# Kernel optimization log

Hardware: AMD Instinct MI355X
Metric: run time of the kernel (lower is better)

The kernel has to match this reference:

```python
"""One inference step of a hybrid diffusion / flow-matching backbone (4 interleaved layers).

Layer pattern: layer l uses token mixer (l mod 2): even layers = bidirectional gated linear
attention (GLA, chunked, low-rank data-dependent decay), odd layers = grouped-query softmax
attention with QK-norm and 2-D axial rotary positions on latent tokens. Each layer is a single
adaLN-modulated pre-RMSNorm sub-layer whose branch carries a SiLU gate path (Mamba-block style).
Context tokens are an un-noised prefix of the same trunk: modulated by c_ctx, they read only context.
Latent tokens read context through cached context keys/values (attention layers) and by starting
each directional scan from that direction's final context state (GLA layers).

Inputs:
  x_prompt  (BATCH, SEQ, D_MODEL)            context tokens of new requests (group i)
  x_sample  (DEC_BATCH, DEC_SEQ, D_MODEL)    noisy latent tokens, grid of width GRID_W (group ii)
  state_gla (DEC_BATCH, N_GLA, 2, GLA_HEADS, GLA_DK, GLA_DV)   final context scan states [fwd, bwd]
  cache_k   (DEC_BATCH, N_ATT, PAST_LEN, ATT_KV_HEADS, HEAD_DIM) context keys (QK-normed, no rotary)
  cache_v   (DEC_BATCH, N_ATT, PAST_LEN, ATT_KV_HEADS, HEAD_DIM) context values
  c         (DEC_BATCH, D_MODEL)             conditioning vector of each denoising request
  c_ctx     (D_MODEL,)                       learned constant conditioning of context tokens
  + weights.
Output tuple (y_prompt, y_sample, state_gla_new, cache_k_new, cache_v_new):
  y_prompt      (BATCH, SEQ, D_MODEL)
  y_sample      (DEC_BATCH, DEC_SEQ, D_MODEL)
  state_gla_new (BATCH, N_GLA, 2, GLA_HEADS, GLA_DK, GLA_DV)
  cache_k_new   (BATCH, N_ATT, SEQ, ATT_KV_HEADS, HEAD_DIM)
  cache_v_new   (BATCH, N_ATT, SEQ, ATT_KV_HEADS, HEAD_DIM)
"""
import jax, jax.numpy as jnp
from jax import lax

D_MODEL = 1024
BATCH = 16
SEQ = 256
DEPTH = 4
DEC_BATCH = 4
DEC_SEQ = 1024
PAST_LEN = 256

GRID_W = 64
N_MIXERS = 2
N_GLA = (DEPTH + 1) // 2
N_ATT = DEPTH // 2
GLA_HEADS = 4
GLA_DK = D_MODEL // 2 // GLA_HEADS
GLA_DV = D_MODEL // GLA_HEADS
GLA_RANK = 16
GLA_TAU = 16.0
GLA_CHUNK = 64
GLA_QD = GLA_HEADS * GLA_DK
GLA_VD = GLA_HEADS * GLA_DV
GLA_IN = 2 * GLA_QD + 2 * GLA_VD
HEAD_DIM = 128
ATT_HEADS = D_MODEL // HEAD_DIM
ATT_KV_HEADS = ATT_HEADS // 4
ATT_QD = ATT_HEADS * HEAD_DIM
ATT_KD = ATT_KV_HEADS * HEAD_DIM
ATT_IN = 2 * ATT_QD + 2 * ATT_KD
Q_BLOCK = 128
ROPE_THETA = 10000.0
EPS = 1e-6


def rms_norm(x, g):
    xf = x.astype(jnp.float32)
    y = xf * lax.rsqrt(jnp.mean(xf * xf, axis=-1, keepdims=True) + EPS)
    return (y * g.astype(jnp.float32)).astype(x.dtype)


def rope_2d(x):
    T = x.shape[1]
    rows = T // GRID_W
    row = jnp.repeat(jnp.arange(rows), GRID_W)
    col = jnp.tile(jnp.arange(GRID_W), rows)
    half = HEAD_DIM // 2
    nf = half // 2
    freqs = ROPE_THETA ** (-jnp.arange(nf, dtype=jnp.float32) / nf)

    def rot(seg, pos):
        ang = pos.astype(jnp.float32)[:, None] * freqs[None, :]
        cos = jnp.cos(ang)[None, :, None, :]
        sin = jnp.sin(ang)[None, :, None, :]
        a, b = seg[..., :nf], seg[..., nf:]
        return jnp.concatenate([a * cos - b * sin, b * cos + a * sin], axis=-1)

    xf = x.astype(jnp.float32)
    out = jnp.concatenate([rot(xf[..., :half], row), rot(xf[..., half:], col)], axis=-1)
    return out.astype(x.dtype)


def to_chunks(a):
    B, T, H, d = a.shape
    return a.reshape(B, T // GLA_CHUNK, GLA_CHUNK, H, d).transpose(1, 0, 3, 2, 4)


def gla_chunked(q, k, v, logg, s0):
    B, T, H, _ = q.shape
    qc, kc, vc, gc = (to_chunks(a.astype(jnp.float32)) for a in (q, k, v, logg))
    mask = jnp.tril(jnp.ones((GLA_CHUNK, GLA_CHUNK), dtype=bool))

    def step(S, inp):
        qi, ki, vi, gi = inp
        b = jnp.cumsum(gi, axis=2)
        b_last = b[:, :, -1:, :]
        qe = qi * jnp.exp(b)
        ke = ki * jnp.exp(-b)
        a = jnp.where(mask, jnp.einsum("bhtk,bhsk->bhts", qe, ke), 0.0)
        o = jnp.einsum("bhts,bhsv->bhtv", a, vi) + jnp.einsum("bhtk,bhkv->bhtv", qe, S)
        S = jnp.exp(b_last[:, :, 0, :])[..., None] * S + jnp.einsum(
            "bhsk,bhsv->bhkv", ki * jnp.exp(b_last - b), vi)
        return S, o

    S, o = lax.scan(step, s0.astype(jnp.float32), (qc, kc, vc, gc))
    o = o.transpose(1, 0, 3, 2, 4).reshape(B, T, H, -1)
    return o, S


def gla_mixer(h, w_in, wa1, wa2, ba, onorm, w_out, s0):
    B, T, _ = h.shape
    proj = h @ w_in
    q, k, v, gate = jnp.split(proj, [GLA_QD, 2 * GLA_QD, 2 * GLA_QD + GLA_VD], axis=-1)
    q = q.reshape(B, T, GLA_HEADS, GLA_DK) * (GLA_DK ** -0.5)
    k = k.reshape(B, T, GLA_HEADS, GLA_DK)
    v = v.reshape(B, T, GLA_HEADS, GLA_DV)

    def decay(d):
        z = ((h @ wa1[d]) @ wa2[d] + ba[d]).astype(jnp.float32)
        return (jax.nn.log_sigmoid(z) / GLA_TAU).reshape(B, T, GLA_HEADS, GLA_DK)

    flip = lambda a: a[:, ::-1]
    o_f, s_f = gla_chunked(q, k, v, decay(0), s0[:, 0])
    o_b, s_b = gla_chunked(flip(q), flip(k), flip(v), flip(decay(1)), s0[:, 1])
    o = rms_norm(o_f + flip(o_b), onorm).reshape(B, T, GLA_VD).astype(h.dtype)
    y = (o * jax.nn.silu(gate)) @ w_out
    return y, jnp.stack([s_f, s_b], axis=1).astype(h.dtype)


def attn_project(h, w_in, qn, kn):
    B, T, _ = h.shape
    proj = h @ w_in
    q, k, v, gate = jnp.split(proj, [ATT_QD, ATT_QD + ATT_KD, ATT_QD + 2 * ATT_KD], axis=-1)
    q = rms_norm(q.reshape(B, T, ATT_HEADS, HEAD_DIM), qn)
    k = rms_norm(k.reshape(B, T, ATT_KV_HEADS, HEAD_DIM), kn)
    v = v.reshape(B, T, ATT_KV_HEADS, HEAD_DIM)
    return q, k, v, gate


def attend_blocks(q, keys, vals):
    B, T = q.shape[0], q.shape[1]
    G = ATT_HEADS // ATT_KV_HEADS
    nb = T // Q_BLOCK
    qb = q.reshape(B, nb, Q_BLOCK, ATT_KV_HEADS, G, HEAD_DIM).transpose(1, 0, 2, 3, 4, 5)
    scale = HEAD_DIM ** -0.5

    def one(qblk):
        s = jnp.einsum("bqhgd,bkhd->bhgqk", qblk, keys).astype(jnp.float32) * scale
        p = jax.nn.softmax(s, axis=-1).astype(vals.dtype)
        return jnp.einsum("bhgqk,bkhd->bqhgd", p, vals)

    o = lax.map(one, qb)
    return o.transpose(1, 0, 2, 3, 4, 5).reshape(B, T, ATT_QD)


def split_mod(mod):
    return jnp.split(mod, 3, axis=-1)


def setup_inputs(seed: int = 0) -> dict:
    key = jax.random.key(seed)
    ks = jax.random.split(key, 24)
    f32 = jnp.float32
    nrm = lambda k, shape, s: jax.random.normal(k, shape, f32) * s
    return {
        "x_prompt": nrm(ks[0], (BATCH, SEQ, D_MODEL), 1.0),
        "x_sample": nrm(ks[1], (DEC_BATCH, DEC_SEQ, D_MODEL), 1.0),
        "state_gla": nrm(ks[2], (DEC_BATCH, N_GLA, 2, GLA_HEADS, GLA_DK, GLA_DV), 1.0),
        "cache_k": nrm(ks[3], (DEC_BATCH, N_ATT, PAST_LEN, ATT_KV_HEADS, HEAD_DIM), 1.0),
        "cache_v": nrm(ks[4], (DEC_BATCH, N_ATT, PAST_LEN, ATT_KV_HEADS, HEAD_DIM), 1.0),
        "c": nrm(ks[5], (DEC_BATCH, D_MODEL), 1.0),
        "c_ctx": nrm(ks[6], (D_MODEL,), 1.0),
        "norm_g": 1.0 + nrm(ks[7], (DEPTH, D_MODEL), 0.1),
        "w_ada": nrm(ks[8], (DEPTH, D_MODEL, 3 * D_MODEL), 0.5 * D_MODEL ** -0.5),
        "b_ada": nrm(ks[9], (DEPTH, 3 * D_MODEL), 0.02),
        "gla_w_in": nrm(ks[10], (N_GLA, D_MODEL, GLA_IN), D_MODEL ** -0.5),
        "gla_wa1": nrm(ks[11], (N_GLA, 2, D_MODEL, GLA_RANK), D_MODEL ** -0.5),
        "gla_wa2": nrm(ks[12], (N_GLA, 2, GLA_RANK, GLA_QD), GLA_RANK ** -0.5),
        "gla_ba": nrm(ks[13], (N_GLA, 2, GLA_QD), 0.1),
        "gla_onorm": 1.0 + nrm(ks[14], (N_GLA, GLA_DV), 0.1),
        "gla_w_out": nrm(ks[15], (N_GLA, GLA_VD, D_MODEL), GLA_VD ** -0.5),
        "att_w_in": nrm(ks[16], (N_ATT, D_MODEL, ATT_IN), D_MODEL ** -0.5),
        "att_qnorm": 1.0 + nrm(ks[17], (N_ATT, HEAD_DIM), 0.1),
        "att_knorm": 1.0 + nrm(ks[18], (N_ATT, HEAD_DIM), 0.1),
        "att_w_out": nrm(ks[19], (N_ATT, ATT_QD, D_MODEL), ATT_QD ** -0.5),
    }


def reference(x_prompt, x_sample, state_gla, cache_k, cache_v, c, c_ctx, norm_g, w_ada, b_ada,
              gla_w_in, gla_wa1, gla_wa2, gla_ba, gla_onorm, gla_w_out,
              att_w_in, att_qnorm, att_knorm, att_w_out):
    xp, xs = x_prompt, x_sample
    Bp = xp.shape[0]
    gla_states, ctx_keys, ctx_vals = [], [], []
    for l in range(DEPTH):
        i = l // N_MIXERS
        mod_p = (jax.nn.silu(c_ctx) @ w_ada[l] + b_ada[l])[None, None, :]
        mod_s = (jax.nn.silu(c) @ w_ada[l] + b_ada[l])[:, None, :]
        sh_p, sc_p, gt_p = split_mod(mod_p)
        sh_s, sc_s, gt_s = split_mod(mod_s)
        hp = rms_norm(xp, norm_g[l]) * (1.0 + sc_p) + sh_p
        hs = rms_norm(xs, norm_g[l]) * (1.0 + sc_s) + sh_s
        if l % N_MIXERS == 0:
            s_zero = jnp.zeros((Bp, 2, GLA_HEADS, GLA_DK, GLA_DV), xp.dtype)
            out_p, st = gla_mixer(hp, gla_w_in[i], gla_wa1[i], gla_wa2[i], gla_ba[i],
                                  gla_onorm[i], gla_w_out[i], s_zero)
            out_s, _ = gla_mixer(hs, gla_w_in[i], gla_wa1[i], gla_wa2[i], gla_ba[i],
                                 gla_onorm[i], gla_w_out[i], state_gla[:, i])
            gla_states.append(st)
        else:
            qp, kp, vp, gp = attn_project(hp, att_w_in[i], att_qnorm[i], att_knorm[i])
            out_p = (attend_blocks(qp, kp, vp) * jax.nn.silu(gp)) @ att_w_out[i]
            ctx_keys.append(kp)
            ctx_vals.append(vp)
            qs, ks_, vs, gs = attn_project(hs, att_w_in[i], att_qnorm[i], att_knorm[i])
            qs = rope_2d(qs)
            ks_ = rope_2d(ks_)
            keys = jnp.concatenate([ks_, cache_k[:, i].astype(ks_.dtype)], axis=1)
            vals = jnp.concatenate([vs, cache_v[:, i].astype(vs.dtype)], axis=1)
            out_s = (attend_blocks(qs, keys, vals) * jax.nn.silu(gs)) @ att_w_out[i]
        xp = xp + gt_p * out_p
        xs = xs + gt_s * out_s
    state_gla_new = jnp.stack(gla_states, axis=1)
    cache_k_new = jnp.stack(ctx_keys, axis=1)
    cache_v_new = jnp.stack(ctx_vals, axis=1)
    return (xp, xs, state_gla_new, cache_k_new, cache_v_new)
```

## Files before the change

kernel.hip:

```cpp
#include <hip/hip_runtime.h>
#include <hip/hip_cooperative_groups.h>
#include <stdint.h>
#include <stdio.h>
namespace cg = cooperative_groups;

typedef unsigned short bfr;
using bf16x8 = __attribute__((ext_vector_type(8))) short;
using bf16x4 = __attribute__((ext_vector_type(4))) short;
using f32x16 = __attribute__((ext_vector_type(16))) float;
using f32x4 = __attribute__((ext_vector_type(4))) float;
#define DI __device__ __forceinline__
#define MFMA32(a, b, c) __builtin_amdgcn_mfma_f32_32x32x16_bf16((a), (b), (c), 0, 0, 0)

constexpr int NTOK = 8192;
constexpr int DM = 1024;
constexpr int NPT = 4096;
constexpr float EPSN = 1e-6f;
constexpr int GLA_NPAD = 3200;
constexpr int ATT_N = 2560;

constexpr size_t OFF_WT_GLA_IN = 0;
constexpr size_t OFF_WT_GLA_OUT = OFF_WT_GLA_IN + 2ull * GLA_NPAD * 1024 * 2;
constexpr size_t OFF_WT_ATT_IN = OFF_WT_GLA_OUT + 2ull * 1024 * 1024 * 2;
constexpr size_t OFF_WT_ATT_OUT = OFF_WT_ATT_IN + 2ull * ATT_N * 1024 * 2;
// ... 104 lines not shown
  const float* w = p.in[I_WADA] + (size_t)l * 1024 * 3072 + n0 + cn;
  float a0 = 0, a1 = 0, a2 = 0, a3 = 0, a4 = 0;
#pragma unroll 8
  for (int kk = 0; kk < 128; ++kk) {
    int k = kg * 128 + kk;
    float wv = w[(size_t)k * 3072];
    a0 += sil[k] * wv; a1 += sil[1024 + k] * wv; a2 += sil[2048 + k] * wv; a3 += sil[3072 + k] * wv; a4 += sil[4096 + k] * wv;
  }
  red[(kg * 5 + 0) * 32 + cn] = a0; red[(kg * 5 + 1) * 32 + cn] = a1; red[(kg * 5 + 2) * 32 + cn] = a2;
  red[(kg * 5 + 3) * 32 + cn] = a3; red[(kg * 5 + 4) * 32 + cn] = a4;
  __syncthreads();
  if (tid < 160) {
    int r = tid >> 5;
    float s = p.in[I_BADA][l * 3072 + n0 + cn];
#pragma unroll
    for (int g = 0; g < 8; ++g) s += red[(g * 5 + r) * 32 + cn];
    ((float*)(p.ws + OFF_MOD))[(l * 5 + r) * 3072 + n0 + cn] = s;
  }
  __syncthreads();
}

DI void phase0(const Params& p, unsigned char* smem) {
  constexpr int U_MOD = 384;
  constexpr int U_GIN = 2 * 16 * 48;
  constexpr int U_GA1 = 2 * 2 * 16;
  constexpr int U_GZ = 2;
  constexpr int U_GOUT = 2 * 16 * 16;
  constexpr int U_AIN = 2 * 16 * 40;
  constexpr int U_AOUT = 2 * 16 * 16;
  constexpr int U_ROPE = 1;
  constexpr int U_CK = 64;
  constexpr int U_CV = 4 * 2 * 16;
  constexpr int U_TOTAL = U_MOD + U_GIN + U_GA1 + U_GZ + U_GOUT + U_AIN + U_AOUT + U_ROPE + U_CK + U_CV;
  bfr* wt_gin = (bfr*)(p.ws + OFF_WT_GLA_IN);
  bfr* wt_gout = (bfr*)(p.ws + OFF_WT_GLA_OUT);
  bfr* wt_ain = (bfr*)(p.ws + OFF_WT_ATT_IN);
  bfr* wt_aout = (bfr*)(p.ws + OFF_WT_ATT_OUT);
  const int tid = threadIdx.x;
  for (int unit = blockIdx.x; unit < U_TOTAL; unit += gridDim.x) {
    int u = unit;
    if (u < U_MOD) { mod_unit(p, u, smem); continue; }
    u -= U_MOD;
    if (u < U_GIN) {
      int i = u / 768, r = u % 768, kt = r / 48, nt = r % 48;
      transpose_tile(p.in[I_GWIN] + (size_t)i * 1024 * 3072, 3072, kt * 64, nt * 64, 64,
                     wt_gin + (size_t)i * GLA_NPAD * 1024, 1024, smem);
      continue;
    }
    u -= U_GIN;
    if (u < U_GA1) {
      int id = u / 16, kt = u % 16;
      int i = id >> 1, d = id & 1;
      transpose_tile(p.in[I_GWA1] + (size_t)id * 1024 * 16, 16, kt * 64, 0, 16,
                     wt_gin + ((size_t)i * GLA_NPAD + 3072 + d * 16) * 1024, 1024, smem);
      continue;
    }
    u -= U_GA1;
    if (u < U_GZ) {
      uint4* z = (uint4*)(wt_gin + ((size_t)u * GLA_NPAD + 3104) * 1024);
      for (int e = tid; e < 96 * 1024 / 8; e += 256) z[e] = make_uint4(0, 0, 0, 0);
      continue;
    }
    u -= U_GZ;
    if (u < U_GOUT) {
      int i = u / 256, r = u % 256, kt = r / 16, nt = r % 16;
      transpose_tile(p.in[I_GWOUT] + (size_t)i * 1024 * 1024, 1024, kt * 64, nt * 64, 64,
                     wt_gout + (size_t)i * 1024 * 1024, 1024, smem);
      continue;
    }
    u -= U_GOUT;
    if (u < U_AIN) {
      int i = u / 640, r = u % 640, kt = r / 40, nt = r % 40;
      transpose_tile(p.in[I_AWIN] + (size_t)i * 1024 * ATT_N, ATT_N, kt * 64, nt * 64, 64,
                     wt_ain + (size_t)i * ATT_N * 1024, 1024, smem);
      continue;
    }
    u -= U_AIN;
    if (u < U_AOUT) {
      int i = u / 256, r = u % 256, kt = r / 16, nt = r % 16;
      transpose_tile(p.in[I_AWOUT] + (size_t)i * 1024 * 1024, 1024, kt * 64, nt * 64, 64,
                     wt_aout + (size_t)i * 1024 * 1024, 1024, smem);
      continue;
    }
    u -= U_AOUT;
    if (u < U_ROPE) {
      float* rc = (float*)(p.ws + OFF_ROPE);
      float* rs = rc + 64 * 32;
      for (int e = tid; e < 2048; e += 256) {
        int pos = e >> 5, f = e & 31;
        float fr = powf(10000.0f, -(float)f / 32.0f);
        float ang = (float)pos * fr;
        rc[e] = cosf(ang);
        rs[e] = sinf(ang);
      }
      continue;
    }
    u -= U_ROPE;
    if (u < U_CK) {
      bfr* ks = (bfr*)(p.ws + OFF_KS);
      for (int e = tid; e < 2048; e += 256) {
        size_t idx = (size_t)u * 8192 + (size_t)e * 4;
        int c = idx & 255, t = (idx >> 8) & 255, i = (idx >> 16) & 1, b = (int)(idx >> 17);
        float4 v = *(const float4*)(p.in[I_CK] + idx);
        uint2 o = make_uint2(pack2(v.x, v.y), pack2(v.z, v.w));
        *(uint2*)(ks + ((size_t)(i * 4 + b) * 1280 + 1024 + t) * 256 + c) = o;
      }
      continue;
    }
    u -= U_CK;
    {
      int bi = u / 16, r = u % 16, kt = r / 4, nt = r % 4;
      int b = bi >> 1, i = bi & 1;
      transpose_tile(p.in[I_CV] + (size_t)bi * 256 * 256, 256, kt * 64, nt * 64, 64,
                     (bfr*)(p.ws + OFF_VST) + (size_t)(i * 4 + b) * 256 * 1280 + 1024, 1280, smem);
    }
  }
}

DI void phase_norm(const Params& p, int l) {
  const int lane = threadIdx.x & 63;
  const int gw = blockIdx.x * 4 + (threadIdx.x >> 6), nw = gridDim.x * 4;
  const float* g = p.in[I_NORMG] + l * DM;
  const float* mod = (const float*)(p.ws + OFF_MOD) + (size_t)l * 5 * 3072;
  bfr* h = (bfr*)(p.ws + OFF_H);
  for (int row = gw; row < NTOK; row += nw) {
    const float* x = xrow_ptr(p, l, row);
    float4 v[4];
    float ss = 0.f;
#pragma unroll
    for (int j = 0; j < 4; ++j) {
      v[j] = *(const float4*)(x + lane * 4 + 256 * j);
      ss += v[j].x * v[j].x + v[j].y * v[j].y + v[j].z * v[j].z + v[j].w * v[j].w;
    }
    ss = wave_sum(ss);
    const float rstd = rsqrtf(ss * (1.f / 1024.f) + EPSN);
    const float* mr = mod + modrow(row) * 3072;
#pragma unroll
    for (int j = 0; j < 4; ++j) {
      int c = lane * 4 + 256 * j;
      float4 gg = *(const float4*)(g + c);
      float4 sh = *(const float4*)(mr + c);
      float4 sc = *(const float4*)(mr + 1024 + c);
      float o0 = v[j].x * rstd * gg.x * (1.f + sc.x) + sh.x;
      float o1 = v[j].y * rstd * gg.y * (1.f + sc.y) + sh.y;
      float o2 = v[j].z * rstd * gg.z * (1.f + sc.z) + sh.z;
      float o3 = v[j].w * rstd * gg.w * (1.f + sc.w) + sh.w;
      *(uint2*)(h + (size_t)row * DM + c) = make_uint2(pack2(o0, o1), pack2(o2, o3));
    }
  }
}

DI void gemm_core(const bfr* __restrict__ A, const bfr* __restrict__ Bt, int K, int m0, int n0, unsigned char* smem,
                  f32x16 (&acc)[2][2]) {
  bfr* sA = (bfr*)smem;
  bfr* sB = sA + 2 * 128 * 72;
  const int tid = threadIdx.x, lane = tid & 63, w = tid >> 6, wm = w >> 1, wn = w & 1, r = lane & 31, hh = lane >> 5;
  const int lrow = tid >> 3, lch = (tid & 7) * 8;
  const bfr* gA = A + (size_t)(m0 + lrow) * K + lch;
  const bfr* gB = Bt + (size_t)(n0 + lrow) * K + lch;
#pragma unroll
  for (int a = 0; a < 2; ++a)
#pragma unroll
    for (int b = 0; b < 2; ++b)
#pragma unroll
      for (int i = 0; i < 16; ++i) acc[a][b][i] = 0.f;
  uint4 ra[4], rb[4];
#pragma unroll
  for (int j = 0; j < 4; ++j) {
    ra[j] = *(const uint4*)(gA + (size_t)(32 * j) * K);
    rb[j] = *(const uint4*)(gB + (size_t)(32 * j) * K);
  }
#pragma unroll
  for (int j = 0; j < 4; ++j) {
    *(uint4*)(sA + (lrow + 32 * j) * 72 + lch) = ra[j];
    *(uint4*)(sB + (lrow + 32 * j) * 72 + lch) = rb[j];
  }
  __syncthreads();
  const int KT = K >> 6;
  for (int kt = 0; kt < KT; ++kt) {
    const int cur = kt & 1;
    if (kt + 1 < KT) {
#pragma unroll
      for (int j = 0; j < 4; ++j) {
        ra[j] = *(const uint4*)(gA + (size_t)(32 * j) * K + (kt + 1) * 64);
        rb[j] = *(const uint4*)(gB + (size_t)(32 * j) * K + (kt + 1) * 64);
      }
    }
    const bfr* cA = sA + cur * 128 * 72;
    const bfr* cB = sB + cur * 128 * 72;
#pragma unroll
    for (int kk = 0; kk < 4; ++kk) {
      bf16x8 a[2], b[2];
#pragma unroll
      for (int mb = 0; mb < 2; ++mb) a[mb] = *(const bf16x8*)(cA + (64 * wm + 32 * mb + r) * 72 + 16 * kk + 8 * hh);
#pragma unroll
      for (int nb = 0; nb < 2; ++nb) b[nb] = *(const bf16x8*)(cB + (64 * wn + 32 * nb + r) * 72 + 16 * kk + 8 * hh);
#pragma unroll
      for (int mb = 0; mb < 2; ++mb)
#pragma unroll
        for (int nb = 0; nb < 2; ++nb) acc[mb][nb] = MFMA32(a[mb], b[nb], acc[mb][nb]);
    }
    if (kt + 1 < KT) {
      bfr* nA = sA + (cur ^ 1) * 128 * 72;
      bfr* nB = sB + (cur ^ 1) * 128 * 72;
#pragma unroll
      for (int j = 0; j < 4; ++j) {
        *(uint4*)(nA + (lrow + 32 * j) * 72 + lch) = ra[j];
        *(uint4*)(nB + (lrow + 32 * j) * 72 + lch) = rb[j];
      }
    }
    __syncthreads();
  }
}
DI void stage_acc(const f32x16 (&acc)[2][2], float* sC) {
  const int lane = threadIdx.x & 63, w = threadIdx.x >> 6, wm = w >> 1, wn = w & 1, r = lane & 31, hh = lane >> 5;
#pragma unroll
  for (int mb = 0; mb < 2; ++mb)
#pragma unroll
    for (int nb = 0; nb < 2; ++nb)
#pragma unroll
      for (int i = 0; i < 16; ++i) sC[(64 * wm + 32 * mb + crow(i, hh)) * 132 + 64 * wn + 32 * nb + r] = acc[mb][nb][i];
}
DI void stage_acc_t(const f32x16 (&acc)[2][2], float* sC) {
  const int lane = threadIdx.x & 63, w = threadIdx.x >> 6, wm = w >> 1, wn = w & 1, r = lane & 31, hh = lane >> 5;
#pragma unroll
  for (int mb = 0; mb < 2; ++mb)
#pragma unroll
    for (int nb = 0; nb < 2; ++nb)
#pragma unroll
      for (int g = 0; g < 4; ++g) {
        float4 v = make_float4(acc[mb][nb][4 * g], acc[mb][nb][4 * g + 1], acc[mb][nb][4 * g + 2], acc[mb][nb][4 * g + 3]);
        *(float4*)(sC + (64 * wn + 32 * nb + r) * 132 + 64 * wm + 32 * mb + 8 * g + 4 * hh) = v;
      }
}

struct TileIter {
  int lt, step, nl, mbase, mmask, mshift;
  DI TileIter(int NT) {
    const int nblk = gridDim.x, bid = blockIdx.x;
    if ((nblk & 7) == 0) { mbase = (bid & 7) * 8; lt = bid >> 3; step = nblk >> 3; nl = 8 * NT; mmask = 7; mshift = 3; }
    else { mbase = 0; lt = bid; step = nblk; nl = 64 * NT; mmask = 63; mshift = 6; }
  }
  DI bool valid() const { return lt < nl; }
  DI int mt() const { return mbase + (lt & mmask); }
  DI int nt() const { return lt >> mshift; }
  DI void next() { lt += step; }
};

DI void phase_gla_in(const Params& p, int gi, unsigned char* smem) {
  const bfr* A = (const bfr*)(p.ws + OFF_H);
  const bfr* Bt = (const bfr*)(p.ws + OFF_WT_GLA_IN) + (size_t)gi * GLA_NPAD * 1024;
  bfr* gq = (bfr*)(p.ws + OFF_PROJ + PJ_GQ);
  bfr* gk = (bfr*)(p.ws + OFF_PROJ + PJ_GK);
  bfr* gg = (bfr*)(p.ws + OFF_PROJ + PJ_GG);
  bfr* gvt = (bfr*)(p.ws + OFF_PROJ + PJ_GVT);
  float* tb = (float*)(p.ws + OFF_TBUF);
  float* sC = (float*)smem;
  const int tid = threadIdx.x;
  constexpr int NT = 25, MT = 64;
  for (TileIter ti(NT); ti.valid(); ti.next()) {
    const int mt = ti.mt(), nt = ti.nt(), m0 = mt * 128, n0 = nt * 128;
    f32x16 acc[2][2];
    gemm_core(A, Bt, 1024, m0, n0, smem, acc);
    if (nt >= 8 && nt < 16) {
      stage_acc_t(acc, sC);
      __syncthreads();
#pragma unroll 4
      for (int it = 0; it < 16; ++it) {
        int idx = it * 256 + tid, col = idx >> 5, r4 = (idx & 31) * 4;
        float4 v = *(const float4*)(sC + col * 132 + r4);
        *(uint2*)(gvt + (size_t)((nt - 8) * 128 + col) * NTOK + m0 + r4) = make_uint2(pack2(v.x, v.y), pack2(v.z, v.w));
      }
    } else {
      stage_acc(acc, sC);
      __syncthreads();
#pragma unroll 4
      for (int it = 0; it < 16; ++it) {
        int idx = it * 256 + tid, row = idx >> 5, c4 = (idx & 31) * 4;
        float4 v = *(const float4*)(sC + row * 132 + c4);
        size_t grow = m0 + row;
        if (nt < 4) {
          const float s = 0.08838834764831845f;
          *(uint2*)(gq + grow * 512 + n0 + c4) = make_uint2(pack2(v.x * s, v.y * s), pack2(v.z * s, v.w * s));
        } else if (nt < 8) {
          *(uint2*)(gk + grow * 512 + (n0 - 512) + c4) = make_uint2(pack2(v.x, v.y), pack2(v.z, v.w));
        } else if (nt < 24) {
          *(uint2*)(gg + grow * 1024 + (n0 - 2048) + c4) =
              make_uint2(pack2(siluf(v.x), siluf(v.y)), pack2(siluf(v.z), siluf(v.w)));
        } else {
          if (c4 < 32) *(float4*)(tb + grow * 32 + c4) = v;
        }
      }
    }
    __syncthreads();
  }
}

DI void phase_gla_prep(const Params& p, int gi, unsigned char* smem) {
  const bfr* gq = (const bfr*)(p.ws + OFF_PROJ + PJ_GQ);
  const bfr* gk = (const bfr*)(p.ws + OFF_PROJ + PJ_GK);
  const float* tb = (const float*)(p.ws + OFF_TBUF);
  bfr* qe_o = (bfr*)(p.ws + OFF_QE);
  bfr* kdt_o = (bfr*)(p.ws + OFF_KDT);
  bfr* a_o = (bfr*)(p.ws + OFF_ABUF);
  float* el_o = (float*)(p.ws + OFF_ELAST);
  bfr* sQ = (bfr*)smem;
  bfr* sK = sQ + 64 * 136;
  float* tl = (float*)(sK + 64 * 136);
  float* tot = tl + 64 * 16;
  const int tid = threadIdx.x, lane = tid & 63, w = tid >> 6, r = lane & 31, hh = lane >> 5;
  const int dk = tid & 127, half = tid >> 7;
  for (int u = blockIdx.x; u < 1024; u += gridDim.x) {
    const int d = u >> 9, cgi = (u >> 2) & 127, hd = u & 3;
    const int token0 = cgi * 64;
    {
      int s = tid >> 2, j4 = (tid & 3) * 4;
      *(float4*)(tl + s * 16 + j4) = *(const float4*)(tb + (size_t)(token0 + s) * 32 + d * 16 + j4);
    }
#pragma unroll
    for (int j = 0; j < 4; ++j) {
      int id = j * 256 + tid, row = id >> 4, ch = (id & 15) * 8;
      *(uint4*)(sQ + row * 136 + ch) = *(const uint4*)(gq + (size_t)(token0 + row) * 512 + hd * 128 + ch);
      *(uint4*)(sK + row * 136 + ch) = *(const uint4*)(gk + (size_t)(token0 + row) * 512 + hd * 128 + ch);
    }
    float w2[16];
    const float* wa2 = p.in[I_GWA2] + (size_t)(gi * 2 + d) * 16 * 512 + hd * 128 + dk;
#pragma unroll
    for (int j = 0; j < 16; ++j) w2[j] = wa2[j * 512];
    const float bias = p.in[I_GBA][(gi * 2 + d) * 512 + hd * 128 + dk];
    __syncthreads();
    float pc[32];
    float cum = 0.f;
#pragma unroll
    for (int sl = 0; sl < 32; ++sl) {
      const float* tr = tl + (half * 32 + sl) * 16;
      float z = bias;
#pragma unroll
      for (int j4 = 0; j4 < 4; ++j4) {
        float4 tv = *(const float4*)(tr + j4 * 4);
        z += tv.x * w2[j4 * 4] + tv.y * w2[j4 * 4 + 1] + tv.z * w2[j4 * 4 + 2] + tv.w * w2[j4 * 4 + 3];
      }
      float lg = (fminf(z, 0.f) - __logf(1.f + __expf(-fabsf(z)))) * (1.f / 16.f);
      cum += lg;
      pc[sl] = cum;
    }
    tot[half * 128 + dk] = cum;
    __syncthreads();
    const float t0 = tot[dk], t1 = tot[128 + dk];
    const float total = t0 + t1;
    const float base = half ? t0 : 0.f;
    const float etot = __expf(total);
    if (half == 0) el_o[(size_t)u * 128 + dk] = etot;
    unsigned kdp[16];
    float kd_prev = 0.f;
#pragma unroll
    for (int sl = 0; sl < 32; ++sl) {
      const int s = half * 32 + sl;
      const float pin = base + pc[sl];
      const float pex = base + (sl == 0 ? 0.f : pc[sl == 0 ? 0 : sl - 1]);
      const float b = d ? (total - pex) : pin;
      const float qv = bf2f(sQ[s * 136 + dk]), kv = bf2f(sK[s * 136 + dk]);
      const float eb = __expf(b), enb = __builtin_amdgcn_rcpf(eb);
      const float qe = qv * eb, ke = kv * enb, kd = kv * (etot * enb);
      sQ[s * 136 + dk] = f2bf(qe);
      sK[s * 136 + dk] = f2bf(ke);
// ... 174 lines not shown
      float v2 = bf2f(a.y & 0xffff) + bf2f(b.y & 0xffff), v3 = bf2f(a.y >> 16) + bf2f(b.y >> 16);
      float ss = wave_sum(v0 * v0 + v1 * v1 + v2 * v2 + v3 * v3);
      float rstd = rsqrtf(ss * (1.f / 256.f) + EPSN);
      float r0 = v0 * rstd * on.x * bf2f(g.x & 0xffff), r1 = v1 * rstd * on.y * bf2f(g.x >> 16);
      float r2 = v2 * rstd * on.z * bf2f(g.y & 0xffff), r3 = v3 * rstd * on.w * bf2f(g.y >> 16);
      *(uint2*)(uo + idx) = make_uint2(pack2(r0, r1), pack2(r2, r3));
    }
  }
}

DI void phase_out_proj(const Params& p, int l, const bfr* Bt, unsigned char* smem) {
  const bfr* A = (const bfr*)(p.ws + OFF_U);
  const float* mod = (const float*)(p.ws + OFF_MOD) + (size_t)l * 5 * 3072;
  float* sC = (float*)smem;
  const int tid = threadIdx.x;
  for (TileIter ti(8); ti.valid(); ti.next()) {
    const int mt = ti.mt(), nt = ti.nt(), m0 = mt * 128, n0 = nt * 128;
    f32x16 acc[2][2];
    gemm_core(A, Bt, 1024, m0, n0, smem, acc);
    stage_acc(acc, sC);
    __syncthreads();
#pragma unroll 4
    for (int it = 0; it < 16; ++it) {
      int idx = it * 256 + tid, row = idx >> 5, c4 = (idx & 31) * 4;
      float4 v = *(const float4*)(sC + row * 132 + c4);
      int grow = m0 + row, col = n0 + c4;
      float4 xo = *(const float4*)(xrow_ptr(p, l, grow) + col);
      float4 gt = *(const float4*)(mod + modrow(grow) * 3072 + 2048 + col);
      float4 o = make_float4(xo.x + gt.x * v.x, xo.y + gt.y * v.y, xo.z + gt.z * v.z, xo.w + gt.w * v.w);
      *(float4*)(p.out + (size_t)grow * DM + col) = o;
    }
    __syncthreads();
  }
}

DI void phase_att_in(const Params& p, int ai, unsigned char* smem) {
  const bfr* A = (const bfr*)(p.ws + OFF_H);
  const bfr* Bt = (const bfr*)(p.ws + OFF_WT_ATT_IN) + (size_t)ai * ATT_N * 1024;
  bfr* aq = (bfr*)(p.ws + OFF_PROJ + PJ_AQ);
  bfr* ag = (bfr*)(p.ws + OFF_PROJ + PJ_AG);
  bfr* akp = (bfr*)(p.ws + OFF_PROJ + PJ_AKP);
  bfr* avpt = (bfr*)(p.ws + OFF_PROJ + PJ_AVPT);
  bfr* ks = (bfr*)(p.ws + OFF_KS);
  bfr* vst = (bfr*)(p.ws + OFF_VST);
  const float* rc = (const float*)(p.ws + OFF_ROPE);
  const float* rs = rc + 64 * 32;
  const float* qn = p.in[I_AQN] + ai * 128;
  const float* kn = p.in[I_AKN] + ai * 128;
  float* sC = (float*)smem;
  const int tid = threadIdx.x;
  constexpr int NT = 20, MT = 64;
  for (TileIter ti(NT); ti.valid(); ti.next()) {
    const int mt = ti.mt(), nt = ti.nt(), m0 = mt * 128, n0 = nt * 128;
    const bool samp = m0 >= NPT;
    f32x16 acc[2][2];
    gemm_core(A, Bt, 1024, m0, n0, smem, acc);
    if (nt == 10 || nt == 11) {
      const int hk = nt - 10;
      stage_acc_t(acc, sC);
      __syncthreads();
      bfr* dst; size_t ldt;
      if (!samp) { int b = m0 >> 8, t0 = m0 & 255; dst = avpt + (size_t)((b * 2 + hk) * 128) * 256 + t0; ldt = 256; }
      else { int b = (m0 - NPT) >> 10, t0 = (m0 - NPT) & 1023; dst = vst + (size_t)(((ai * 4 + b) * 2 + hk) * 128) * 1280 + t0; ldt = 1280; }
#pragma unroll 4
      for (int it = 0; it < 16; ++it) {
        int idx = it * 256 + tid, col = idx >> 5, r4 = (idx & 31) * 4;
        float4 v = *(const float4*)(sC + col * 132 + r4);
        *(uint2*)(dst + (size_t)col * ldt + r4) = make_uint2(pack2(v.x, v.y), pack2(v.z, v.w));
      }
      if (!samp) {
        __syncthreads();
        stage_acc(acc, sC);
        __syncthreads();
        const int b = m0 >> 8, t0 = m0 & 255;
#pragma unroll 4
        for (int it = 0; it < 16; ++it) {
          int idx = it * 256 + tid, row = idx >> 5, c4 = (idx & 31) * 4;
          float4 v = *(const float4*)(sC + row * 132 + c4);
          *(float4*)(p.out + OUT_CV + ((((size_t)b * 2 + ai) * 256 + t0 + row) * 2 + hk) * 128 + c4) = v;
        }
      }
    } else {
      stage_acc(acc, sC);
      __syncthreads();
#pragma unroll 2
      for (int it = 0; it < 16; ++it) {
        int idx = it * 256 + tid, row = idx >> 5, c4 = (idx & 31) * 4;
        float4 v = *(const float4*)(sC + row * 132 + c4);
        const int grow = m0 + row;
        if (nt >= 12) {
          *(uint2*)(ag + (size_t)grow * 1024 + (n0 - 1536) + c4) =
              make_uint2(pack2(siluf(v.x), siluf(v.y)), pack2(siluf(v.z), siluf(v.w)));
        } else {
          float ss = half_sum(v.x * v.x + v.y * v.y + v.z * v.z + v.w * v.w);
          const float rstd = rsqrtf(ss * (1.f / 128.f) + EPSN);
          const float* wn = nt < 8 ? qn : kn;
          float4 wv = *(const float4*)(wn + c4);
          float4 xn = make_float4(v.x * rstd * wv.x, v.y * rstd * wv.y, v.z * rstd * wv.z, v.w * rstd * wv.w);
          float4 o = xn;
          if (samp) {
            const int cp = c4 ^ 32;
            float4 pv = *(const float4*)(sC + row * 132 + cp);
            float4 pw = *(const float4*)(wn + cp);
            float4 pn = make_float4(pv.x * rstd * pw.x, pv.y * rstd * pw.y, pv.z * rstd * pw.z, pv.w * rstd * pw.w);
            const int t = (grow - NPT) & 1023;
            const int pos = (c4 < 64) ? (t >> 6) : (t & 63);
            float4 cs = *(const float4*)(rc + pos * 32 + (c4 & 31));
            float4 sn = *(const float4*)(rs + pos * 32 + (c4 & 31));
            const float sg = (c4 & 32) ? 1.f : -1.f;
            o = make_float4(xn.x * cs.x + sg * pn.x * sn.x, xn.y * cs.y + sg * pn.y * sn.y,
                            xn.z * cs.z + sg * pn.z * sn.z, xn.w * cs.w + sg * pn.w * sn.w);
          }
          if (nt < 8) {
            const float s = 0.08838834764831845f * 1.4426950408889634f;
            *(uint2*)(aq + (size_t)grow * 1024 + n0 + c4) = make_uint2(pack2(o.x * s, o.y * s), pack2(o.z * s, o.w * s));
          } else {
            const int hk = nt - 8;
            uint2 ob = make_uint2(pack2(o.x, o.y), pack2(o.z, o.w));
            if (!samp) {
              const int b = grow >> 8, t = grow & 255;
              *(float4*)(p.out + OUT_CK + ((((size_t)b * 2 + ai) * 256 + t) * 2 + hk) * 128 + c4) = o;
              *(uint2*)(akp + (size_t)grow * 256 + hk * 128 + c4) = ob;
            } else {
              const int b = (grow - NPT) >> 10, t = (grow - NPT) & 1023;
              *(uint2*)(ks + ((size_t)(ai * 4 + b) * 1280 + t) * 256 + hk * 128 + c4) = ob;
            }
          }
        }
      }
    }
    __syncthreads();
  }
}

DI void attn_unit(const Params& p, int ai, bool sample, int unit, unsigned char* smem) {
  int b, hkv, qb, ntile, tokq0;
  const bfr* Kb; const bfr* Vb; size_t ldt;
  if (sample) {
    b = unit >> 6; hkv = (unit >> 5) & 1; qb = unit & 31; ntile = 20;
    tokq0 = NPT + b * 1024 + qb * 32;
    Kb = (const bfr*)(p.ws + OFF_KS) + (size_t)(ai * 4 + b) * 1280 * 256 + hkv * 128;
    Vb = (const bfr*)(p.ws + OFF_VST) + (size_t)(((ai * 4 + b) * 2 + hkv) * 128) * 1280; ldt = 1280;
  } else {
    b = unit >> 4; hkv = (unit >> 3) & 1; qb = unit & 7; ntile = 4;
    tokq0 = b * 256 + qb * 32;
    Kb = (const bfr*)(p.ws + OFF_PROJ + PJ_AKP) + (size_t)(b * 256) * 256 + hkv * 128;
    Vb = (const bfr*)(p.ws + OFF_PROJ + PJ_AVPT) + (size_t)((b * 2 + hkv) * 128) * 256; ldt = 256;
  }
  const bfr* aq = (const bfr*)(p.ws + OFF_PROJ + PJ_AQ);
  const bfr* ag = (const bfr*)(p.ws + OFF_PROJ + PJ_AG);
  bfr* uo = (bfr*)(p.ws + OFF_U);
  const int tid = threadIdx.x, lane = tid & 63, w = tid >> 6, r = lane & 31, hh = lane >> 5;
  const int hq = hkv * 4 + w;
  bfr* sK = (bfr*)smem;
  bfr* sV = sK + 2 * 64 * 136;
  bf16x8 qf[8];
#pragma unroll
  for (int kk = 0; kk < 8; ++kk) qf[kk] = *(const bf16x8*)(aq + (size_t)(tokq0 + r) * 1024 + hq * 128 + 16 * kk + 8 * hh);
  f32x16 oacc[4];
#pragma unroll
  for (int a = 0; a < 4; ++a)
#pragma unroll
    for (int i = 0; i < 16; ++i) oacc[a][i] = 0.f;
  float m_run = -INFINITY, l_run = 0.f;
  uint4 rk[4], rv[4];
  const int krow = tid >> 4, kch = (tid & 15) * 8;
  const int vrow = tid >> 3, vch = (tid & 7) * 8;
#pragma unroll
  for (int j = 0; j < 4; ++j) {
    rk[j] = *(const uint4*)(Kb + (size_t)(krow + 16 * j) * 256 + kch);
    rv[j] = *(const uint4*)(Vb + (size_t)(vrow + 32 * j) * ldt + vch);
  }
#pragma unroll
  for (int j = 0; j < 4; ++j) {
    *(uint4*)(sK + (krow + 16 * j) * 136 + kch) = rk[j];
    *(uint4*)(sV + (vrow + 32 * j) * 72 + vch) = rv[j];
  }
  __syncthreads();
  for (int kt = 0; kt < ntile; ++kt) {
    const int cur = kt & 1;
    {
      const int key0 = (kt + 1 < ntile ? kt + 1 : kt) * 64;
#pragma unroll
      for (int j = 0; j < 4; ++j) {
        rk[j] = *(const uint4*)(Kb + (size_t)(key0 + krow + 16 * j) * 256 + kch);
        rv[j] = *(const uint4*)(Vb + (size_t)(vrow + 32 * j) * ldt + key0 + vch);
      }
    }
    const bfr* cK = sK + cur * 64 * 136;
    const bfr* cV = sV + cur * 128 * 72;
    f32x16 sacc[2];
#pragma unroll
    for (int kb = 0; kb < 2; ++kb) {
#pragma unroll
      for (int i = 0; i < 16; ++i) sacc[kb][i] = 0.f;
#pragma unroll
      for (int kk = 0; kk < 8; ++kk) {
        bf16x8 a = *(const bf16x8*)(cK + (32 * kb + r) * 136 + 16 * kk + 8 * hh);
        sacc[kb] = MFMA32(a, qf[kk], sacc[kb]);
      }
    }
    float mt = sacc[0][0];
#pragma unroll
    for (int kb = 0; kb < 2; ++kb)
#pragma unroll
      for (int i = 0; i < 16; ++i) mt = fmaxf(mt, sacc[kb][i]);
    mt = fmaxf(mt, __shfl_xor(mt, 32));
    const float m_new = fmaxf(m_run, mt);
    const float alpha = __builtin_amdgcn_exp2f(m_run - m_new);
    m_run = m_new;
    float ls = 0.f;
#pragma unroll
    for (int kb = 0; kb < 2; ++kb)
#pragma unroll
      for (int i = 0; i < 16; ++i) { float pv = __builtin_amdgcn_exp2f(sacc[kb][i] - m_new); sacc[kb][i] = pv; ls += pv; }
    l_run = l_run * alpha + ls;
#pragma unroll
    for (int a = 0; a < 4; ++a)
#pragma unroll
      for (int i = 0; i < 16; ++i) oacc[a][i] *= alpha;
#pragma unroll
    for (int kb = 0; kb < 2; ++kb)
#pragma unroll
      for (int s2 = 0; s2 < 2; ++s2) {
        unsigned pk[4];
#pragma unroll
        for (int j = 0; j < 4; ++j) pk[j] = pack2(sacc[kb][8 * s2 + 2 * j], sacc[kb][8 * s2 + 2 * j + 1]);
        bf16x8 pb = __builtin_bit_cast(bf16x8, make_uint4(pk[0], pk[1], pk[2], pk[3]));
#pragma unroll
        for (int dvb = 0; dvb < 4; ++dvb) {
          const bfr* vp = cV + (32 * dvb + r) * 72 + 32 * kb + 16 * s2 + 4 * hh;
          uint2 lo = *(const uint2*)vp, hi = *(const uint2*)(vp + 8);
          bf16x8 av = __builtin_bit_cast(bf16x8, make_uint4(lo.x, lo.y, hi.x, hi.y));
          oacc[dvb] = MFMA32(av, pb, oacc[dvb]);
        }
      }
    {
      bfr* nK = sK + (cur ^ 1) * 64 * 136;
      bfr* nV = sV + (cur ^ 1) * 128 * 72;
#pragma unroll
      for (int j = 0; j < 4; ++j) {
        *(uint4*)(nK + (krow + 16 * j) * 136 + kch) = rk[j];
        *(uint4*)(nV + (vrow + 32 * j) * 72 + vch) = rv[j];
      }
    }
    __syncthreads();
  }
  const float lt = l_run + __shfl_xor(l_run, 32);
  const float inv = 1.f / lt;
#pragma unroll
  for (int dvb = 0; dvb < 4; ++dvb)
#pragma unroll
    for (int g = 0; g < 4; ++g) {
      size_t idx = (size_t)(tokq0 + r) * 1024 + hq * 128 + 32 * dvb + 8 * g + 4 * hh;
      uint2 gv = *(const uint2*)(ag + idx);
      float o0 = oacc[dvb][4 * g] * inv * bf2f(gv.x & 0xffff), o1 = oacc[dvb][4 * g + 1] * inv * bf2f(gv.x >> 16);
      float o2 = oacc[dvb][4 * g + 2] * inv * bf2f(gv.y & 0xffff), o3 = oacc[dvb][4 * g + 3] * inv * bf2f(gv.y >> 16);
      *(uint2*)(uo + idx) = make_uint2(pack2(o0, o1), pack2(o2, o3));
    }
}
DI void phase_attn(const Params& p, int ai, unsigned char* smem) {
  const int nb = gridDim.x, bid = blockIdx.x;
  int idx, step;
  if (nb >= 512) { idx = bid; step = bid < 256 ? 512 : nb - 256; }
  else { idx = bid; step = nb; }
  for (; idx < 512; idx += step) {
    const bool sample = idx < 256;
    attn_unit(p, ai, sample, sample ? idx : idx - 256, smem);
  }
}


#define XB_TMO      128
#define XB_XCNT(j)  (256  + 64 * (j))
#define XB_XSUB(j)  (1280 + 64 * (j))
#define XB_XGEN(j)  (2304 + 64 * (j))
#define XB_TOP      3328
#define XB_TOPGEN   3392
#define XCD_BAR_WORDS 3456
#define XB_SPIN_CAP (1u << 18)
#define LAS __attribute__((address_space(3)))
DI unsigned xb_ld(unsigned* p) { return __hip_atomic_load(p, __ATOMIC_RELAXED, __HIP_MEMORY_SCOPE_AGENT); }
DI unsigned xb_add(unsigned* p, unsigned v) { return __hip_atomic_fetch_add(p, v, __ATOMIC_RELAXED, __HIP_MEMORY_SCOPE_AGENT); }
DI unsigned xb_xcc_id() { return (unsigned)__builtin_amdgcn_s_getreg((3 << 11) | 20) & 0xFu; }
#define XB_SPIN(cond, bar) do { unsigned _sp = 0; while (cond) { __builtin_amdgcn_s_sleep(1); \
    if ((++_sp & 255u) == 0u) { if (xb_ld(&(bar)[XB_TMO])) break; if (_sp > XB_SPIN_CAP) { atomicAdd(&(bar)[XB_TMO], 1u); break; } } } } while (0)
struct XcdBarrier { unsigned* bar; unsigned x; volatile LAS unsigned* st; };
DI XcdBarrier xcd_barrier_post(unsigned* bar, volatile LAS unsigned* st) {
  XcdBarrier b; b.bar = bar; b.x = xb_xcc_id(); b.st = st;
  if (threadIdx.x == 0) (void)xb_add(&bar[XB_XCNT(b.x)], 1u);
  return b;
}
DI void xcd_barrier_complete(unsigned* bar, unsigned x, unsigned& nloc, unsigned& nx) {
  const unsigned G = gridDim.x * gridDim.y * gridDim.z;
  unsigned sum, cnt, mine, sp = 0u;
  for (;;) {
    sum = 0u; cnt = 0u; mine = 0u;
#pragma unroll
    for (unsigned j = 0; j < 16; ++j) { const unsigned c = xb_ld(&bar[XB_XCNT(j)]); sum += c; cnt += (c > 0u) ? 1u : 0u; mine = (j == x) ? c : mine; }
    if (sum == G) break;
    __builtin_amdgcn_s_sleep(1);
    if ((++sp & 255u) == 0u) { if (xb_ld(&bar[XB_TMO])) break; if (sp > XB_SPIN_CAP) { atomicAdd(&bar[XB_TMO], 1u); break; } }
  }
  nloc = mine > 0u ? mine : 1u; nx = cnt > 0u ? cnt : 1u;
}
DI void xcd_barrier(const XcdBarrier& b) {
  asm volatile("s_waitcnt vmcnt(0)" ::: "memory");
  __syncthreads();
  if (threadIdx.x == 0) {
    unsigned* bar = b.bar;
    __builtin_amdgcn_s_waitcnt(0);
    unsigned nloc = b.st[0], nx = b.st[1];
    if (nloc == 0u) { xcd_barrier_complete(bar, b.x, nloc, nx); b.st[0] = nloc; b.st[1] = nx; }
    const unsigned old = xb_add(&bar[XB_XSUB(b.x)], 1u);
    const unsigned gen = old / nloc;
    if (old + 1u == (gen + 1u) * nloc) {
      __builtin_amdgcn_fence(__ATOMIC_RELEASE, "agent");
      asm volatile("s_waitcnt vmcnt(0)" ::: "memory");
      const unsigned og = xb_add(&bar[XB_TOP], 1u);
      const unsigned tg = og / nx;
      if (og + 1u == (tg + 1u) * nx) xb_add(&bar[XB_TOPGEN], 1u);
      else XB_SPIN(xb_ld(&bar[XB_TOPGEN]) == tg, bar);
      __builtin_amdgcn_fence(__ATOMIC_ACQUIRE, "agent");
      xb_add(&bar[XB_XGEN(b.x)], 1u);
      asm volatile("s_waitcnt vmcnt(0)" ::: "memory");
    } else {
      XB_SPIN(xb_ld(&bar[XB_XGEN(b.x)]) == gen, bar);
      __builtin_amdgcn_fence(__ATOMIC_ACQUIRE, "agent");
      asm volatile("s_waitcnt vmcnt(0)" ::: "memory");
    }
  }
  __syncthreads();
}

#ifndef REP_P0
#define REP_P0 1
#endif
#ifndef REP_SMALL
#define REP_SMALL 1
#endif
#ifndef REP_GIN
#define REP_GIN 1
#endif
#ifndef REP_AIN
#define REP_AIN 1
#endif
#ifndef REP_SCAN
#define REP_SCAN 1
#endif
#ifndef REP_ATT
#define REP_ATT 1
#endif
#ifndef REP_OUT0
#define REP_OUT0 1
#endif
#ifndef REP_SYNC
#define REP_SYNC 1
#endif
#define SYNC() do { xcd_barrier(xb); if (REP_SYNC >= 2) xcd_barrier(xb); if (REP_SYNC >= 3) xcd_barrier(xb); } while (0)
#define RUN(n, stmt) do { stmt; SYNC(); if ((n) >= 2) { stmt; SYNC(); } } while (0)

__global__ void __launch_bounds__(256, 2) fwd_megakernel(Params p) {
  __shared__ __attribute__((aligned(16))) unsigned char smem[SMEM_BYTES];
  __shared__ uint4 xb_words;
  cg::grid_group grid = cg::this_grid();
  if (p.never) grid.sync();
  if (threadIdx.x == 0) xb_words = make_uint4(0u, 0u, 0u, 0u);
  __syncthreads();
  XcdBarrier xb = xcd_barrier_post((unsigned*)(p.ws + OFF_BAR), (volatile LAS unsigned*)&xb_words);
  RUN(REP_P0, phase0(p, smem));
  RUN(REP_SMALL, phase_norm(p, 0));
  RUN(REP_GIN, phase_gla_in(p, 0, smem));
  RUN(REP_SMALL, phase_gla_prep(p, 0, smem));
  RUN(REP_SCAN, phase_gla_scan(p, 0, smem));
  RUN(REP_SMALL, phase_gla_post(p, 0));
  RUN(REP_OUT0, phase_out_proj(p, 0, (const bfr*)(p.ws + OFF_WT_GLA_OUT), smem));
  RUN(REP_SMALL, phase_norm(p, 1));
  RUN(REP_AIN, phase_att_in(p, 0, smem));
  RUN(REP_ATT, phase_attn(p, 0, smem));
  phase_out_proj(p, 1, (const bfr*)(p.ws + OFF_WT_ATT_OUT), smem); SYNC();
  RUN(REP_SMALL, phase_norm(p, 2));
  RUN(REP_GIN, phase_gla_in(p, 1, smem));
  RUN(REP_SMALL, phase_gla_prep(p, 1, smem));
  RUN(REP_SCAN, phase_gla_scan(p, 1, smem));
  RUN(REP_SMALL, phase_gla_post(p, 1));
  phase_out_proj(p, 2, (const bfr*)(p.ws + OFF_WT_GLA_OUT) + (size_t)1024 * 1024, smem); SYNC();
  RUN(REP_SMALL, phase_norm(p, 3));
  RUN(REP_AIN, phase_att_in(p, 1, smem));
  RUN(REP_ATT, phase_attn(p, 1, smem));
  phase_out_proj(p, 3, (const bfr*)(p.ws + OFF_WT_ATT_OUT) + (size_t)1024 * 1024, smem);
}

extern "C" void kernel_launch(void* const* d_in, const int* in_sizes, int n_in, void* d_out, int out_size, void* d_ws,
                              size_t ws_size, hipStream_t stream) {
  static int grid_blocks = 0;
  if (!grid_blocks) {
    int dev = 0, cus = 0, per_cu = 0;
    hipGetDevice(&dev);
    hipDeviceGetAttribute(&cus, hipDeviceAttributeMultiprocessorCount, dev);
    hipOccupancyMaxActiveBlocksPerMultiprocessor(&per_cu, fwd_megakernel, 256, 0);
    if (per_cu > 2) per_cu = 2;
    if (per_cu < 1) per_cu = 1;
    grid_blocks = cus * per_cu;
  }
  Params p{};
  for (int i = 0; i < 20; ++i) p.in[i] = (const float*)d_in[i];
  p.out = (float*)d_out;
  p.ws = (unsigned char*)d_ws;
  p.never = 0;
  p.pad = 0;
  hipMemsetAsync((unsigned char*)d_ws + OFF_BAR, 0, 3456 * 4, stream);
  void* args[] = {&p};
  hipError_t e = hipLaunchCooperativeKernel((void*)fwd_megakernel, dim3(grid_blocks), dim3(256), args, 0, stream);
  if (e != hipSuccess) fprintf(stderr, "cooperative launch failed: %s (grid %d)\n", hipGetErrorString(e), grid_blocks);
}
```

Before: 1.132 ms.

## Use direct global-to-LDS loads with XOR swizzle in GEMM and attention tiles

Replaces the register-staged double buffering in the shared GEMM core and the attention inner loop with global_load_lds direct-to-LDS transfers. Tiles are stored unpadded, using an XOR swizzle on 16-byte chunks to avoid bank conflicts, and the fragment reads are rewritten to match. This saves VGPRs and removes the LDS write instructions, but it adds a full vmcnt(0) wait each iteration, and the barrier word now sits at the end of the shared buffer so that LDS base offsets line up.

```diff
diff --git a/kernel.hip b/kernel.hip
--- a/kernel.hip
+++ b/kernel.hip
@@ -280,65 +280,60 @@
 
 DI void gemm_core(const bfr* __restrict__ A, const bfr* __restrict__ Bt, int K, int m0, int n0, unsigned char* smem,
                   f32x16 (&acc)[2][2]) {
-  bfr* sA = (bfr*)smem;
-  bfr* sB = sA + 2 * 128 * 72;
+  unsigned char* sA = smem;
+  unsigned char* sB = smem + 32768;
   const int tid = threadIdx.x, lane = tid & 63, w = tid >> 6, wm = w >> 1, wn = w & 1, r = lane & 31, hh = lane >> 5;
-  const int lrow = tid >> 3, lch = (tid & 7) * 8;
-  const bfr* gA = A + (size_t)(m0 + lrow) * K + lch;
-  const bfr* gB = Bt + (size_t)(n0 + lrow) * K + lch;
+  const bfr* gA = A + (size_t)m0 * K;
+  const bfr* gB = Bt + (size_t)n0 * K;
+  int goff[4];
+#pragma unroll
+  for (int i = 0; i < 4; ++i) {
+    const int row = (i * 4 + w) * 8 + (lane >> 3);
+    goff[i] = row * K + (((lane & 7) ^ ((row >> 1) & 7)) << 3);
+  }
 #pragma unroll
   for (int a = 0; a < 2; ++a)
 #pragma unroll
     for (int b = 0; b < 2; ++b)
 #pragma unroll
       for (int i = 0; i < 16; ++i) acc[a][b][i] = 0.f;
-  uint4 ra[4], rb[4];
-#pragma unroll
-  for (int j = 0; j < 4; ++j) {
-    ra[j] = *(const uint4*)(gA + (size_t)(32 * j) * K);
-    rb[j] = *(const uint4*)(gB + (size_t)(32 * j) * K);
-  }
-#pragma unroll
-  for (int j = 0; j < 4; ++j) {
-    *(uint4*)(sA + (lrow + 32 * j) * 72 + lch) = ra[j];
-    *(uint4*)(sB + (lrow + 32 * j) * 72 + lch) = rb[j];
-  }
+#define GEMM_STAGE(buf, kt)                                                                                         \
+  do {                                                                                                              \
+    _Pragma("unroll") for (int i = 0; i < 4; ++i) {                                                                 \
+      __builtin_amdgcn_global_load_lds((const unsigned*)(gA + goff[i] + (kt) * 64),                                 \
+                                       (unsigned*)(sA + (buf) * 16384 + (i * 4 + w) * 1024), 16, 0, 0);            \
+      __builtin_amdgcn_global_load_lds((const unsigned*)(gB + goff[i] + (kt) * 64),                                 \
+                                       (unsigned*)(sB + (buf) * 16384 + (i * 4 + w) * 1024), 16, 0, 0);            \
+    }                                                                                                               \
+  } while (0)
+  GEMM_STAGE(0, 0);
+  asm volatile("s_waitcnt vmcnt(0)" ::: "memory");
   __syncthreads();
+  const int swz = (r >> 1) & 7;
+  const int arow = (64 * wm + r) * 128, brow = (64 * wn + r) * 128;
   const int KT = K >> 6;
   for (int kt = 0; kt < KT; ++kt) {
     const int cur = kt & 1;
-    if (kt + 1 < KT) {
-#pragma unroll
-      for (int j = 0; j < 4; ++j) {
-        ra[j] = *(const uint4*)(gA + (size_t)(32 * j) * K + (kt + 1) * 64);
-        rb[j] = *(const uint4*)(gB + (size_t)(32 * j) * K + (kt + 1) * 64);
-      }
-    }
-    const bfr* cA = sA + cur * 128 * 72;
-    const bfr* cB = sB + cur * 128 * 72;
+    if (kt + 1 < KT) GEMM_STAGE(cur ^ 1, kt + 1);
+    const unsigned char* cA = sA + cur * 16384 + arow;
+    const unsigned char* cB = sB + cur * 16384 + brow;
 #pragma unroll
     for (int kk = 0; kk < 4; ++kk) {
+      const int co = ((2 * kk + hh) ^ swz) << 4;
       bf16x8 a[2], b[2];
 #pragma unroll
-      for (int mb = 0; mb < 2; ++mb) a[mb] = *(const bf16x8*)(cA + (64 * wm + 32 * mb + r) * 72 + 16 * kk + 8 * hh);
-#pragma unroll
-      for (int nb = 0; nb < 2; ++nb) b[nb] = *(const bf16x8*)(cB + (64 * wn + 32 * nb + r) * 72 + 16 * kk + 8 * hh);
+      for (int mb = 0; mb < 2; ++mb) a[mb] = *(const bf16x8*)(cA + mb * 4096 + co);
+#pragma unroll
+      for (int nb = 0; nb < 2; ++nb) b[nb] = *(const bf16x8*)(cB + nb * 4096 + co);
 #pragma unroll
       for (int mb = 0; mb < 2; ++mb)
 #pragma unroll
         for (int nb = 0; nb < 2; ++nb) acc[mb][nb] = MFMA32(a[mb], b[nb], acc[mb][nb]);
     }
-    if (kt + 1 < KT) {
-      bfr* nA = sA + (cur ^ 1) * 128 * 72;
-      bfr* nB = sB + (cur ^ 1) * 128 * 72;
-#pragma unroll
-      for (int j = 0; j < 4; ++j) {
-        *(uint4*)(nA + (lrow + 32 * j) * 72 + lch) = ra[j];
-        *(uint4*)(nB + (lrow + 32 * j) * 72 + lch) = rb[j];
-      }
-    }
-    __syncthreads();
-  }
+    asm volatile("s_waitcnt vmcnt(0)" ::: "memory");
+    __syncthreads();
+  }
+#undef GEMM_STAGE
 }
 DI void stage_acc(const f32x16 (&acc)[2][2], float* sC) {
   const int lane = threadIdx.x & 63, w = threadIdx.x >> 6, wm = w >> 1, wn = w & 1, r = lane & 31, hh = lane >> 5;
@@ -819,8 +814,8 @@
   bfr* uo = (bfr*)(p.ws + OFF_U);
   const int tid = threadIdx.x, lane = tid & 63, w = tid >> 6, r = lane & 31, hh = lane >> 5;
   const int hq = hkv * 4 + w;
-  bfr* sK = (bfr*)smem;
-  bfr* sV = sK + 2 * 64 * 136;
+  unsigned char* sK = smem;
+  unsigned char* sV = smem + 32768;
   bf16x8 qf[8];
 #pragma unroll
   for (int kk = 0; kk < 8; ++kk) qf[kk] = *(const bf16x8*)(aq + (size_t)(tokq0 + r) * 1024 + hq * 128 + 16 * kk + 8 * hh);
@@ -830,32 +825,32 @@
 #pragma unroll
     for (int i = 0; i < 16; ++i) oacc[a][i] = 0.f;
   float m_run = -INFINITY, l_run = 0.f;
-  uint4 rk[4], rv[4];
-  const int krow = tid >> 4, kch = (tid & 15) * 8;
-  const int vrow = tid >> 3, vch = (tid & 7) * 8;
-#pragma unroll
-  for (int j = 0; j < 4; ++j) {
-    rk[j] = *(const uint4*)(Kb + (size_t)(krow + 16 * j) * 256 + kch);
-    rv[j] = *(const uint4*)(Vb + (size_t)(vrow + 32 * j) * ldt + vch);
-  }
-#pragma unroll
-  for (int j = 0; j < 4; ++j) {
-    *(uint4*)(sK + (krow + 16 * j) * 136 + kch) = rk[j];
-    *(uint4*)(sV + (vrow + 32 * j) * 72 + vch) = rv[j];
-  }
+  int koff[4], voff[4];
+#pragma unroll
+  for (int i = 0; i < 4; ++i) {
+    const int krow = (i * 4 + w) * 4 + (lane >> 4);
+    koff[i] = krow * 256 + (((lane & 15) ^ (krow & 15)) << 3);
+    const int vrow = (i * 4 + w) * 8 + (lane >> 3);
+    voff[i] = vrow * (int)ldt + (((lane & 7) ^ ((vrow >> 1) & 7)) << 3);
+  }
+#define ATT_STAGE(buf, kt)                                                                                          \
+  do {                                                                                                              \
+    _Pragma("unroll") for (int i = 0; i < 4; ++i) {                                                                 \
+      __builtin_amdgcn_global_load_lds((const unsigned*)(Kb + koff[i] + (kt) * (64 * 256)),                         \
+                                       (unsigned*)(sK + (buf) * 16384 + (i * 4 + w) * 1024), 16, 0, 0);            \
+      __builtin_amdgcn_global_load_lds((const unsigned*)(Vb + voff[i] + (kt) * 64),                                 \
+                                       (unsigned*)(sV + (buf) * 16384 + (i * 4 + w) * 1024), 16, 0, 0);            \
+    }                                                                                                               \
+  } while (0)
+  ATT_STAGE(0, 0);
+  asm volatile("s_waitcnt vmcnt(0)" ::: "memory");
   __syncthreads();
+  const int kswz = r & 15, vswz = (r >> 1) & 7;
   for (int kt = 0; kt < ntile; ++kt) {
     const int cur = kt & 1;
-    {
-      const int key0 = (kt + 1 < ntile ? kt + 1 : kt) * 64;
-#pragma unroll
-      for (int j = 0; j < 4; ++j) {
-        rk[j] = *(const uint4*)(Kb + (size_t)(key0 + krow + 16 * j) * 256 + kch);
-        rv[j] = *(const uint4*)(Vb + (size_t)(vrow + 32 * j) * ldt + key0 + vch);
-      }
-    }
-    const bfr* cK = sK + cur * 64 * 136;
-    const bfr* cV = sV + cur * 128 * 72;
+    if (kt + 1 < ntile) ATT_STAGE(cur ^ 1, kt + 1);
+    const unsigned char* cK = sK + cur * 16384 + r * 256;
+    const unsigned char* cV = sV + cur * 16384 + r * 128 + 8 * hh;
     f32x16 sacc[2];
 #pragma unroll
     for (int kb = 0; kb < 2; ++kb) {
@@ -863,7 +858,7 @@
       for (int i = 0; i < 16; ++i) sacc[kb][i] = 0.f;
 #pragma unroll
       for (int kk = 0; kk < 8; ++kk) {
-        bf16x8 a = *(const bf16x8*)(cK + (32 * kb + r) * 136 + 16 * kk + 8 * hh);
+        bf16x8 a = *(const bf16x8*)(cK + kb * 8192 + (((2 * kk + hh) ^ kswz) << 4));
         sacc[kb] = MFMA32(a, qf[kk], sacc[kb]);
       }
     }
@@ -894,25 +889,19 @@
 #pragma unroll
         for (int j = 0; j < 4; ++j) pk[j] = pack2(sacc[kb][8 * s2 + 2 * j], sacc[kb][8 * s2 + 2 * j + 1]);
         bf16x8 pb = __builtin_bit_cast(bf16x8, make_uint4(pk[0], pk[1], pk[2], pk[3]));
+        const int c0 = 4 * kb + 2 * s2;
 #pragma unroll
         for (int dvb = 0; dvb < 4; ++dvb) {
-          const bfr* vp = cV + (32 * dvb + r) * 72 + 32 * kb + 16 * s2 + 4 * hh;
-          uint2 lo = *(const uint2*)vp, hi = *(const uint2*)(vp + 8);
+          const unsigned char* vp = cV + dvb * 4096;
+          uint2 lo = *(const uint2*)(vp + ((c0 ^ vswz) << 4)), hi = *(const uint2*)(vp + (((c0 + 1) ^ vswz) << 4));
           bf16x8 av = __builtin_bit_cast(bf16x8, make_uint4(lo.x, lo.y, hi.x, hi.y));
           oacc[dvb] = MFMA32(av, pb, oacc[dvb]);
         }
       }
-    {
-      bfr* nK = sK + (cur ^ 1) * 64 * 136;
-      bfr* nV = sV + (cur ^ 1) * 128 * 72;
-#pragma unroll
-      for (int j = 0; j < 4; ++j) {
-        *(uint4*)(nK + (krow + 16 * j) * 136 + kch) = rk[j];
-        *(uint4*)(nV + (vrow + 32 * j) * 72 + vch) = rv[j];
-      }
-    }
-    __syncthreads();
-  }
+    asm volatile("s_waitcnt vmcnt(0)" ::: "memory");
+    __syncthreads();
+  }
+#undef ATT_STAGE
   const float lt = l_run + __shfl_xor(l_run, 32);
   const float inv = 1.f / lt;
 #pragma unroll
@@ -1028,13 +1017,12 @@
 #define RUN(n, stmt) do { stmt; SYNC(); if ((n) >= 2) { stmt; SYNC(); } } while (0)
 
 __global__ void __launch_bounds__(256, 2) fwd_megakernel(Params p) {
-  __shared__ __attribute__((aligned(16))) unsigned char smem[SMEM_BYTES];
-  __shared__ uint4 xb_words;
+  __shared__ __attribute__((aligned(16))) unsigned char smem[SMEM_BYTES + 16];
   cg::grid_group grid = cg::this_grid();
   if (p.never) grid.sync();
-  if (threadIdx.x == 0) xb_words = make_uint4(0u, 0u, 0u, 0u);
+  if (threadIdx.x == 0) *(uint4*)(smem + SMEM_BYTES) = make_uint4(0u, 0u, 0u, 0u);
   __syncthreads();
-  XcdBarrier xb = xcd_barrier_post((unsigned*)(p.ws + OFF_BAR), (volatile LAS unsigned*)&xb_words);
+  XcdBarrier xb = xcd_barrier_post((unsigned*)(p.ws + OFF_BAR), (volatile LAS unsigned*)(smem + SMEM_BYTES));
   RUN(REP_P0, phase0(p, smem));
   RUN(REP_SMALL, phase_norm(p, 0));
   RUN(REP_GIN, phase_gla_in(p, 0, smem));
```

After: 1.014 ms. -10.4%, faster.
